# Performance work log

Measured on AMD Instinct MI355X. Metric: run time of the kernel, lower is better.

The kernel has to match this reference:

```python
import jax, jax.numpy as jnp
from jax import lax

D_MODEL = 1024
BATCH = 32
SEQ = 2048
DEPTH = 1

RW_HEADS = 8
RW_HEAD = 64
RW_WIDTH = RW_HEADS * RW_HEAD
DECAY_LORA = 64
AAA_LORA = 64
GATE_LORA = 128
SHIFT_WIDTH = 3
MLA_HEADS = 8
QK_NOPE = 64
QK_ROPE = 32
V_HEAD = 64
Q_LORA = 384
KV_LORA = 256
ROPE_THETA = 10000.0
Q_BLOCK = 128
D_FF = 4 * D_MODEL
LN_EPS = 1e-5
RMS_EPS = 1e-6
GN_EPS = 64e-5
L2_EPS = 1e-12
DN_ALPHA = (2.0 * DEPTH) ** 0.25
DN_BETA = (8.0 * DEPTH) ** -0.25

RW_SPLITS = (RW_WIDTH, RW_WIDTH, RW_WIDTH, DECAY_LORA, DECAY_LORA, AAA_LORA, AAA_LORA, GATE_LORA)
RW_COLS = sum(RW_SPLITS)
IN_SPLITS = (RW_COLS, Q_LORA, KV_LORA, QK_ROPE, D_MODEL, D_MODEL)
D_IN = sum(IN_SPLITS)


def _offsets(sizes):
    return [sum(sizes[:i + 1]) for i in range(len(sizes) - 1)]


def layer_norm(x, g, b):
    xf = x.astype(jnp.float32)
    mu = jnp.mean(xf, -1, keepdims=True)
    var = jnp.mean(jnp.square(xf - mu), -1, keepdims=True)
    return ((xf - mu) * lax.rsqrt(var + LN_EPS)).astype(x.dtype) * g + b


def rms_norm(x, g):
    xf = x.astype(jnp.float32)
    return (xf * lax.rsqrt(jnp.mean(xf * xf, -1, keepdims=True) + RMS_EPS)).astype(x.dtype) * g


def rope(x, pos):
    half = x.shape[-1] // 2
    inv = ROPE_THETA ** (-jnp.arange(half, dtype=jnp.float32) / half)
    ang = pos.astype(jnp.float32)[..., None] * inv
    ang = ang.reshape(ang.shape[:2] + (1,) * (x.ndim - 3) + (half,))
    cos, sin = jnp.cos(ang), jnp.sin(ang)
    xf = x.astype(jnp.float32)
    x1, x2 = xf[..., :half], xf[..., half:]
    return jnp.concatenate([x1 * cos - x2 * sin, x1 * sin + x2 * cos], -1).astype(x.dtype)


def centred_dwconv(x, w):
    pad = SHIFT_WIDTH // 2
    return lax.conv_general_dilated(
        x, w[:, None, :].astype(x.dtype), window_strides=(1,), padding=[(pad, pad)],
        dimension_numbers=("NWC", "WIO", "NWC"), feature_group_count=x.shape[-1])


def rwkv7_scan(r, w, k, v, a, b, reverse):
    def step(state, inp):
        r_t, w_t, k_t, v_t, a_t, b_t = inp
        sa = jnp.einsum("bhij,bhj->bhi", state, a_t)
        state = (state * w_t[:, :, None, :] + sa[..., None] * b_t[:, :, None, :]
                 + v_t[..., None] * k_t[:, :, None, :])
        return state, jnp.einsum("bhij,bhj->bhi", state, r_t)
    xs = tuple(jnp.moveaxis(t, 1, 0) for t in (r, w, k, v, a, b))
    s0 = jnp.zeros((r.shape[0], r.shape[2], r.shape[3], r.shape[3]), jnp.float32)
    _, y = lax.scan(step, s0, xs, reverse=reverse)
    return jnp.moveaxis(y, 0, 1)


def rwkv7_branch(z, conv_w, w0, w2, a0, a2, k_k, k_a, r_k, g2, lnx_g, lnx_b):
    B, S, _ = z.shape
    z = centred_dwconv(z, conv_w)
    r, k, v, zwf, zwb, zaf, zab, zg = jnp.split(z, _offsets(RW_SPLITS), axis=-1)
    heads = lambda t: t.astype(jnp.float32).reshape(B, S, RW_HEADS, RW_HEAD)
    pheads = lambda t: t.astype(jnp.float32).reshape(RW_HEADS, RW_HEAD)
    r_h, k_h, v_h = heads(r), heads(k), heads(v)
    kk = k_h * pheads(k_k)
    kk = kk / jnp.maximum(jnp.sqrt(jnp.sum(kk * kk, -1, keepdims=True)), L2_EPS)
    k_a_h = pheads(k_a)
    outs = []
    for d, (zw, za, rev) in enumerate(((zwf, zaf, False), (zwb, zab, True))):
        w_log = -jax.nn.softplus(-(pheads(w0[d]) + heads(jnp.tanh(zw.astype(jnp.float32)) @ w2[d]))) - 0.5
        decay = jnp.exp(-jnp.exp(w_log))
        a = jax.nn.sigmoid(pheads(a0[d]) + heads(za @ a2[d]))
        k_d = k_h * (1.0 + (a - 1.0) * k_a_h)
        outs.append(rwkv7_scan(r_h, decay, k_d, v_h, -kk, kk * a, rev))
    y = outs[0] + outs[1]
    mu = jnp.mean(y, -1, keepdims=True)
    var = jnp.mean(jnp.square(y - mu), -1, keepdims=True)
    y = ((y - mu) * lax.rsqrt(var + GN_EPS)).reshape(B, S, RW_WIDTH) * lnx_g + lnx_b
    bonus = (jnp.sum(r_h * k_h * pheads(r_k), -1, keepdims=True) * v_h).reshape(B, S, RW_WIDTH)
    g = jax.nn.sigmoid(zg) @ g2
    return ((y + bonus) * g).astype(z.dtype)


def mla_branch(z_q, z_kv, z_kr, pos, q_norm_g, kv_norm_g, w_uq, w_ukv):
    B, S, _ = z_q.shape
    q = (rms_norm(z_q, q_norm_g) @ w_uq).reshape(B, S, MLA_HEADS, QK_NOPE + QK_ROPE)
    q = jnp.concatenate([q[..., :QK_NOPE], rope(q[..., QK_NOPE:], pos)], -1)
    kv = (rms_norm(z_kv, kv_norm_g) @ w_ukv).reshape(B, S, MLA_HEADS, QK_NOPE + V_HEAD)
    k_pe = rope(z_kr, pos)
    k = jnp.concatenate(
        [kv[..., :QK_NOPE], jnp.broadcast_to(k_pe[:, :, None, :], (B, S, MLA_HEADS, QK_ROPE))], -1)
    v = kv[..., QK_NOPE:]
    scale = (QK_NOPE + QK_ROPE) ** -0.5
    n_blk = S // Q_BLOCK
    q_blocks = jnp.moveaxis(q.reshape(B, n_blk, Q_BLOCK, MLA_HEADS, QK_NOPE + QK_ROPE), 1, 0)

    def attend(qb):
        s = jnp.einsum("bqhd,bkhd->bhqk", qb, k).astype(jnp.float32) * scale
        p = jax.nn.softmax(s, axis=-1).astype(v.dtype)
        return jnp.einsum("bhqk,bkhv->bqhv", p, v)

    o = lax.map(attend, q_blocks)
    return jnp.moveaxis(o, 0, 1).reshape(B, S, MLA_HEADS * V_HEAD)


def setup_inputs(seed: int = 0) -> dict:
    key = jax.random.key(seed)
    ks = jax.random.split(key, 32)
    L = DEPTH
    nrm = lambda k, shape, s: jax.random.normal(k, shape, jnp.float32) * s

    x = nrm(ks[0], (BATCH, SEQ, D_MODEL), 1.0)
    c = nrm(ks[1], (BATCH, D_MODEL), 1.0)
    offs = jax.random.randint(ks[2], (BATCH, 1), 0, 64, dtype=jnp.int32)
    positions = jnp.arange(SEQ, dtype=jnp.int32)[None, :] + offs

    w_ada = nrm(ks[3], (L, D_MODEL, 6 * D_MODEL), 0.2 * D_MODEL ** -0.5)
    b_ada = nrm(ks[4], (L, 6 * D_MODEL), 0.01)

    w_in = nrm(ks[5], (L, D_MODEL, D_IN), D_MODEL ** -0.5)
    w_in = w_in.at[:, :, 2 * RW_WIDTH:3 * RW_WIDTH].multiply(DN_BETA)

    rw_conv = jnp.broadcast_to(jnp.array([0.25, 0.5, 0.25], jnp.float32)[None, :, None],
                               (L, SHIFT_WIDTH, RW_COLS)) + nrm(ks[6], (L, SHIFT_WIDTH, RW_COLS), 0.02)
    lin = jnp.linspace(0.0, 1.0, RW_WIDTH, dtype=jnp.float32) ** 0.9
    rw_w0 = (-6.0 + 5.0 * lin)[None, None, :] + nrm(ks[7], (L, 2, RW_WIDTH), 0.1)
    rw_w2 = nrm(ks[8], (L, 2, DECAY_LORA, RW_WIDTH), 0.1 * DECAY_LORA ** -0.5)
    rw_a0 = nrm(ks[9], (L, 2, RW_WIDTH), 0.1)
    rw_a2 = nrm(ks[10], (L, 2, AAA_LORA, RW_WIDTH), 0.5 * AAA_LORA ** -0.5)
    rw_k_k = 0.85 + nrm(ks[11], (L, RW_WIDTH), 0.02)
    rw_k_a = 1.0 + nrm(ks[12], (L, RW_WIDTH), 0.02)
    rw_r_k = nrm(ks[13], (L, RW_WIDTH), 0.1)
    rw_g2 = nrm(ks[14], (L, GATE_LORA, RW_WIDTH), GATE_LORA ** -0.5)
    rw_lnx_g = 1.0 + nrm(ks[15], (L, RW_WIDTH), 0.02)
    rw_lnx_b = nrm(ks[16], (L, RW_WIDTH), 0.02)

    mla_q_norm_g = 1.0 + nrm(ks[17], (L, Q_LORA), 0.02)
    mla_kv_norm_g = 1.0 + nrm(ks[18], (L, KV_LORA), 0.02)
    mla_w_uq = nrm(ks[19], (L, Q_LORA, MLA_HEADS * (QK_NOPE + QK_ROPE)), Q_LORA ** -0.5)
    mla_w_ukv = nrm(ks[20], (L, KV_LORA, MLA_HEADS, QK_NOPE + V_HEAD), KV_LORA ** -0.5)
    mla_w_ukv = mla_w_ukv.at[..., QK_NOPE:].multiply(DN_BETA).reshape(L, KV_LORA, MLA_HEADS * (QK_NOPE + V_HEAD))

    w_br_rwkv = nrm(ks[21], (L, RW_WIDTH, D_MODEL), DN_BETA * RW_WIDTH ** -0.5)
    w_br_mla = nrm(ks[22], (L, MLA_HEADS * V_HEAD, D_MODEL), DN_BETA * (MLA_HEADS * V_HEAD) ** -0.5)
    w_out = nrm(ks[23], (L, D_MODEL, D_MODEL), DN_BETA * D_MODEL ** -0.5)
    ln1_g = 1.0 + nrm(ks[24], (L, D_MODEL), 0.02)
    ln1_b = nrm(ks[25], (L, D_MODEL), 0.02)

    w_ff1 = nrm(ks[26], (L, D_MODEL, D_FF), D_MODEL ** -0.5)
    w_ff2 = nrm(ks[27], (L, D_FF, D_MODEL), DN_BETA * D_FF ** -0.5)
    ln2_g = 1.0 + nrm(ks[28], (L, D_MODEL), 0.02)
    ln2_b = nrm(ks[29], (L, D_MODEL), 0.02)

    return {"x": x, "c": c, "positions": positions, "w_ada": w_ada, "b_ada": b_ada, "w_in": w_in,
            "rw_conv": rw_conv, "rw_w0": rw_w0, "rw_w2": rw_w2, "rw_a0": rw_a0, "rw_a2": rw_a2,
            "rw_k_k": rw_k_k, "rw_k_a": rw_k_a, "rw_r_k": rw_r_k, "rw_g2": rw_g2,
            "rw_lnx_g": rw_lnx_g, "rw_lnx_b": rw_lnx_b, "mla_q_norm_g": mla_q_norm_g,
            "mla_kv_norm_g": mla_kv_norm_g, "mla_w_uq": mla_w_uq, "mla_w_ukv": mla_w_ukv,
            "w_br_rwkv": w_br_rwkv, "w_br_mla": w_br_mla, "w_out": w_out, "ln1_g": ln1_g, "ln1_b": ln1_b,
            "w_ff1": w_ff1, "w_ff2": w_ff2, "ln2_g": ln2_g, "ln2_b": ln2_b}


def reference(x, c, positions, w_ada, b_ada, w_in, rw_conv, rw_w0, rw_w2, rw_a0, rw_a2, rw_k_k, rw_k_a,
              rw_r_k, rw_g2, rw_lnx_g, rw_lnx_b, mla_q_norm_g, mla_kv_norm_g, mla_w_uq, mla_w_ukv,
              w_br_rwkv, w_br_mla, w_out, ln1_g, ln1_b, w_ff1, w_ff2, ln2_g, ln2_b):
    c_act = jax.nn.silu(c)
    for l in range(DEPTH):
        mod = (c_act @ w_ada[l] + b_ada[l])[:, None, :]
        shift1, scale1, gate1, shift2, scale2, gate2 = jnp.split(mod, 6, axis=-1)

        h = x * (1.0 + scale1) + shift1
        z = h @ w_in[l]
        z_rw, z_q, z_kv, z_kr, z_ga, z_gb = jnp.split(z, _offsets(IN_SPLITS), axis=-1)
        y_rw = rwkv7_branch(z_rw, rw_conv[l], rw_w0[l], rw_w2[l], rw_a0[l], rw_a2[l], rw_k_k[l],
                            rw_k_a[l], rw_r_k[l], rw_g2[l], rw_lnx_g[l], rw_lnx_b[l])
        y_mla = mla_branch(z_q, z_kv, z_kr, positions, mla_q_norm_g[l], mla_kv_norm_g[l],
                           mla_w_uq[l], mla_w_ukv[l])
        mixed = (jax.nn.sigmoid(z_ga) * (y_rw @ w_br_rwkv[l])
                 + jax.nn.sigmoid(z_gb) * (y_mla @ w_br_mla[l]))
        x = layer_norm(DN_ALPHA * x + (1.0 + gate1) * (mixed @ w_out[l]), ln1_g[l], ln1_b[l])

        h = x * (1.0 + scale2) + shift2
        ff = jnp.square(jax.nn.relu(h @ w_ff1[l])) @ w_ff2[l]
        x = layer_norm(DN_ALPHA * x + (1.0 + gate2) * ff, ln2_g[l], ln2_b[l])
    return x
```

## Files before the change

### kernel.hip

```cpp
#include <hip/hip_runtime.h>
#include <hip/hip_cooperative_groups.h>
#include <stdint.h>
#include <stdio.h>
namespace cg = cooperative_groups;

#define DI __device__ __forceinline__
typedef unsigned short bf16_t;
typedef short bf16x8 __attribute__((ext_vector_type(8)));
typedef float f32x2 __attribute__((ext_vector_type(2)));
typedef float f32x4 __attribute__((ext_vector_type(4)));
typedef float f32x16 __attribute__((ext_vector_type(16)));
typedef unsigned u32x2 __attribute__((ext_vector_type(2)));
typedef unsigned u32x4 __attribute__((ext_vector_type(4)));
typedef __bf16 bf16x2_t __attribute__((ext_vector_type(2)));

constexpr int NB = 32, SEQ = 2048, DM = 1024, NTOK = NB * SEQ;
constexpr int DIN = 4640, DIN_PAD = 4864, DFF = 4096;
constexpr int NTHR = 512;
constexpr float DN_ALPHA = 1.189207115002721f;
constexpr size_t MiB = 1u << 20;
constexpr size_t OFF_MOD = 1 * MiB, OFF_PART = 512 * MiB, OFF_WIN = 8 * MiB, OFF_WFF1 = 18 * MiB, OFF_WFF2 = 26 * MiB, OFF_WOUT = 34 * MiB,
                 OFF_WBR1 = 36 * MiB, OFF_WBR2 = 37 * MiB, OFF_WUQ = 38 * MiB, OFF_WUKV = 39 * MiB, OFF_WW2 = 40 * MiB, OFF_WA2 = 40 * MiB + 262144,
                 OFF_WG2 = 40 * MiB + 524288, OFF_RSQ = 41 * MiB, OFF_RSKV = 41 * MiB + 524288, OFF_KINV = 42 * MiB, OFF_RKDOT = 44 * MiB, OFF_CS = 46 * MiB;
constexpr size_t OFF_HBF = 56 * MiB, OFF_TW = 56 * MiB, OFF_ZA = 72 * MiB, OFF_SG = 88 * MiB, OFF_YF = 104 * MiB;
// ... 155 lines not shown
    const char* sp = smem + st * GSTAGE;
    bf16x8 bfr[4];
#pragma unroll
    for (int i = 0; i < 4; ++i) bfr[i] = *(const bf16x8*)(sp + bbase + i * 1024);
#pragma unroll
    for (int hf = 0; hf < 2; ++hf) {
      bf16x8 af[4];
#pragma unroll
      for (int i = 0; i < 4; ++i) af[i] = *(const bf16x8*)(sp + abase + (hf * 4 + i) * 1024);
#pragma unroll
      for (int mi = 0; mi < 4; ++mi) {
#pragma unroll
        for (int ni = 0; ni < 4; ++ni) acc[hf * 4 + mi][ni] = __builtin_amdgcn_mfma_f32_16x16x32_bf16(bfr[ni], af[mi], acc[hf * 4 + mi][ni], 0, 0, 0);
        const int pc = hf * 4 + mi;
        if (issue) { if (pc == 0 || pc == 2) dma16(ga_ + (size_t)(pc >> 1) * 16 * lda, da + (pc >> 1) * 1024); else if (pc == 4 || pc == 6) dma16(gb_ + (size_t)((pc - 4) >> 1) * bstep * ldb, db + ((pc - 4) >> 1) * 1024); }
      }
    }
    st = (st == 2) ? 0 : st + 1; st2 = (st2 == 2) ? 0 : st2 + 1;
  }
  asm volatile("s_waitcnt lgkmcnt(0)" ::: "memory");
  __builtin_amdgcn_s_barrier();
  asm volatile("" ::: "memory");
#undef GEMM_ISSUE
}
DI void zero_acc(f32x4 (&acc)[MI][4]) {
#pragma unroll
  for (int i = 0; i < MI; ++i)
#pragma unroll
    for (int j = 0; j < 4; ++j) acc[i][j] = (f32x4){0.f, 0.f, 0.f, 0.f};
}

template <class Epi, bool PERMB = false>
DI void gemm_phase(const bf16_t* A, int lda, const bf16_t* Bt, int ldb, int M, int N, int K, char* smem, const Epi& epi) {
  const int nN = N / 256, nT = (M / 256) * nN;
  const int lane = tidx() & 63, wid = tidx() >> 6;
  const int xg = blockIdx.x & 7, jg = blockIdx.x >> 3, per = gridDim.x >> 3;
  for (int t0 = 0; t0 < nT; t0 += gridDim.x) {
    int t = t0 + xg * per + jg;
    if (nN == 16 && gridDim.x == 256) { const int tmr = (xg >> 1) * 4 + (jg >> 3), tnr = (xg & 1) * 8 + (jg & 7); t = t0 + tmr * 16 + tnr; }
    if (t >= nT) continue;
    const int m0 = (t / nN) * 256, n0 = (t % nN) * 256;
    f32x4 acc[MI][4];
    zero_acc(acc);
    gemm_tile_acc<PERMB>(acc, A, lda, Bt, ldb, m0, n0, K, smem);
    epi(acc, m0 + (wid >> 2) * 128, n0 + (wid & 3) * 64, lane);
  }
}

struct EpiIn {
  char* ws;
  DI void operator()(f32x4 (&acc)[MI][4], int rb, int cb, int lane) const {
    bf16_t *zrw = (bf16_t*)(ws + OFF_ZRW), *zq = (bf16_t*)(ws + OFF_ZQ), *zkv = (bf16_t*)(ws + OFF_ZKV), *zkr = (bf16_t*)(ws + OFF_ZKR), *ga = (bf16_t*)(ws + OFF_GA), *gb = (bf16_t*)(ws + OFF_GB);
#pragma unroll
    for (int ni = 0; ni < 4; ++ni) {
      const int col = cb + ni * 16 + (lane >> 4) * 4;
      if (col >= DIN) continue;
#pragma unroll
      for (int mi = 0; mi < MI; ++mi) {
        int row_ = rb + mi * 16 + (lane & 15); asm volatile("" : "+v"(row_));
        const size_t row = row_;
        f32x4 v = acc[mi][ni];
        bf16_t* d;
        if (col < 1920) d = zrw + row * 1920 + col;
        else if (col < 2304) d = zq + row * 384 + (col - 1920);
        else if (col < 2560) d = zkv + row * 256 + (col - 2304);
        else if (col < 2592) d = zkr + row * 32 + (col - 2560);
        else {
          v = (f32x4){sigm(v[0]), sigm(v[1]), sigm(v[2]), sigm(v[3])};
          d = (col < 3616) ? ga + row * 1024 + (col - 2592) : gb + row * 1024 + (col - 3616);
        }
        *(u32x2*)d = (u32x2){pk2(v[0], v[1]), pk2(v[2], v[3])};
      }
    }
  }
};

constexpr float QSCALE = 0.10206207261596577f * 1.4426950408889634f;
struct EpiQ {
  char* ws;
  DI void operator()(f32x4 (&acc)[MI][4], int rb, int cb, int lane) const {
    bf16_t* Q = (bf16_t*)(ws + OFF_Q); const float* rsq = (const float*)(ws + OFF_RSQ); const float* cs = (const float*)(ws + OFF_CS);
#pragma unroll
    for (int mi = 0; mi < MI; ++mi) {
      if (!(mi & 1)) asm volatile("" ::: "memory");
      int row = rb + mi * 16 + (lane & 15); asm volatile("" : "+v"(row));
      const int b = row / SEQ, s = row % SEQ;
      const float rs = rsq[row] * QSCALE;
#pragma unroll
      for (int ni = 0; ni < 4; ++ni) {
        const int nt = (cb >> 4) + ni, h = nt / 6, sub = nt % 6;
        bf16_t* d = Q + ((size_t)(b * 8 + h) * SEQ + s) * 96;
        const int c4 = (lane >> 4) * 4;
        if (sub < 4) { const f32x4 v = acc[mi][ni] * rs; *(u32x2*)(d + sub * 16 + c4) = (u32x2){pk2(v[0], v[1]), pk2(v[2], v[3])}; }
        else if (sub == 4) {
          if (ni < 3) {
            const f32x4 x1 = acc[mi][ni] * rs, x2 = acc[mi][ni + 1 < 4 ? ni + 1 : 3] * rs;
            const f32x4 co = *(const f32x4*)(cs + (size_t)row * 32 + c4), si = *(const f32x4*)(cs + (size_t)row * 32 + 16 + c4);
            const f32x4 o1 = x1 * co - x2 * si, o2 = x1 * si + x2 * co;
            *(u32x2*)(d + 64 + c4) = (u32x2){pk2(o1[0], o1[1]), pk2(o1[2], o1[3])};
            *(u32x2*)(d + 80 + c4) = (u32x2){pk2(o2[0], o2[1]), pk2(o2[2], o2[3])};
          }
        }
      }
    }
  }
};
struct EpiKV {
  char* ws;
  DI void operator()(f32x4 (&acc)[MI][4], int rb, int cb, int lane) const {
    bf16_t* Kn = (bf16_t*)(ws + OFF_KN); bf16_t* VT = (bf16_t*)(ws + OFF_VT); const float* rskv = (const float*)(ws + OFF_RSKV);
    const int h = cb >> 7, isv = (cb >> 6) & 1;
#pragma unroll
    for (int mi = 0; mi < MI; ++mi) {
      if (!(mi & 1)) asm volatile("" ::: "memory");
      int row = rb + mi * 16 + (lane & 15); asm volatile("" : "+v"(row));
      const int b = row / SEQ, s = row % SEQ;
      const float rs = rskv[row];
#pragma unroll
      for (int ni = 0; ni < 4; ++ni) {
        const int d0 = ni * 16 + (lane >> 4) * 4;
        const f32x4 v = acc[mi][ni] * rs;
        if (!isv) *(u32x2*)(Kn + ((size_t)(b * 8 + h) * SEQ + s) * 64 + d0) = (u32x2){pk2(v[0], v[1]), pk2(v[2], v[3])};
        else {
          bf16_t* d = VT + ((size_t)(b * 8 + h) * 64 + d0) * SEQ + s;
          d[0] = f2bf(v[0]); d[SEQ] = f2bf(v[1]); d[2 * SEQ] = f2bf(v[2]); d[3 * SEQ] = f2bf(v[3]);
        }
      }
    }
  }
};
struct EpiG {
  char* ws; const float *lnx_g, *lnx_b;
  DI void operator()(f32x4 (&acc)[MI][4], int rb, int cb, int lane) const {
    const bf16_t *yf = (const bf16_t*)(ws + OFF_YF), *yb = (const bf16_t*)(ws + OFF_YB), *V = (const bf16_t*)(ws + OFF_V);
    const float* rkdot = (const float*)(ws + OFF_RKDOT); bf16_t* yrw = (bf16_t*)(ws + OFF_YRW);
    const int h = cb >> 6;
#pragma unroll
    for (int mi = 0; mi < MI; ++mi) {
      int row_ = rb + mi * 16 + (lane & 15); asm volatile("" : "+v"(row_) :: "memory");
      const size_t row = row_;
      f32x4 y[4]; float sum = 0.f;
#pragma unroll
      for (int ni = 0; ni < 4; ++ni) {
        const size_t o = row * 512 + cb + ni * 16 + (lane >> 4) * 4;
        const u32x2 a = *(const u32x2*)(yf + o), b2 = *(const u32x2*)(yb + o);
        y[ni] = (f32x4){bflo(a[0]) + bflo(b2[0]), bfhi(a[0]) + bfhi(b2[0]), bflo(a[1]) + bflo(b2[1]), bfhi(a[1]) + bfhi(b2[1])};
        sum += (y[ni][0] + y[ni][1]) + (y[ni][2] + y[ni][3]);
      }
      sum += __shfl_xor(sum, 16); sum += __shfl_xor(sum, 32);
      const float mean = sum * (1.f / 64.f);
      float q = 0.f;
#pragma unroll
      for (int ni = 0; ni < 4; ++ni) { const f32x4 dd = y[ni] - mean; q += (dd[0] * dd[0] + dd[1] * dd[1]) + (dd[2] * dd[2] + dd[3] * dd[3]); }
      q += __shfl_xor(q, 16); q += __shfl_xor(q, 32);
      const float rstd = rsqrtf(q * (1.f / 64.f) + 64e-5f);
      const float rk = rkdot[row * 8 + h];
#pragma unroll
      for (int ni = 0; ni < 4; ++ni) {
        const int col = cb + ni * 16 + (lane >> 4) * 4;
        const f32x4 g = *(const f32x4*)(lnx_g + col), be = *(const f32x4*)(lnx_b + col);
        const u32x2 vv = *(const u32x2*)(V + row * 512 + col);
        const f32x4 vf = (f32x4){bflo(vv[0]), bfhi(vv[0]), bflo(vv[1]), bfhi(vv[1])};
        const f32x4 o = ((y[ni] - mean) * rstd * g + be + vf * rk) * acc[mi][ni];
        *(u32x2*)(yrw + row * 512 + col) = (u32x2){pk2(o[0], o[1]), pk2(o[2], o[3])};
      }
      asm volatile("" ::: "memory");
    }
  }
};
struct EpiG8 {
  char* ws; const float *lnx_g, *lnx_b;
  DI void operator()(f32x4 (&acc)[MI][4], int rb, int cb, int lane) const {
    const bf16_t *yf = (const bf16_t*)(ws + OFF_YF), *yb = (const bf16_t*)(ws + OFF_YB), *V = (const bf16_t*)(ws + OFF_V);
    const float* rkdot = (const float*)(ws + OFF_RKDOT); bf16_t* yrw = (bf16_t*)(ws + OFF_YRW);
    const int h = cb >> 6;
#pragma unroll
    for (int mi = 0; mi < MI; ++mi) {
      int row_ = rb + mi * 16 + (lane & 15); asm volatile("" : "+v"(row_));
      const size_t row = row_;
      f32x4 y[4]; float sum = 0.f;
      u32x4 vv2[2];
#pragma unroll
      for (int pr = 0; pr < 2; ++pr) vv2[pr] = *(const u32x4*)(V + row * 512 + cb + pr * 32 + (lane >> 4) * 8);
      const float rk = rkdot[row * 8 + h];
#pragma unroll
      for (int pr = 0; pr < 2; ++pr) {
        const size_t o = row * 512 + cb + pr * 32 + (lane >> 4) * 8;
        const u32x4 a = *(const u32x4*)(yf + o), b2 = *(const u32x4*)(yb + o);
        y[2 * pr] = (f32x4){bflo(a[0]) + bflo(b2[0]), bfhi(a[0]) + bfhi(b2[0]), bflo(a[1]) + bflo(b2[1]), bfhi(a[1]) + bfhi(b2[1])};
        y[2 * pr + 1] = (f32x4){bflo(a[2]) + bflo(b2[2]), bfhi(a[2]) + bfhi(b2[2]), bflo(a[3]) + bflo(b2[3]), bfhi(a[3]) + bfhi(b2[3])};
        sum += ((y[2 * pr][0] + y[2 * pr][1]) + (y[2 * pr][2] + y[2 * pr][3])) + ((y[2 * pr + 1][0] + y[2 * pr + 1][1]) + (y[2 * pr + 1][2] + y[2 * pr + 1][3]));
      }
      sum += __shfl_xor(sum, 16); sum += __shfl_xor(sum, 32);
      const float mean = sum * (1.f / 64.f);
      float q = 0.f;
#pragma unroll
      for (int ni = 0; ni < 4; ++ni) { const f32x4 dd = y[ni] - mean; q += (dd[0] * dd[0] + dd[1] * dd[1]) + (dd[2] * dd[2] + dd[3] * dd[3]); }
      q += __shfl_xor(q, 16); q += __shfl_xor(q, 32);
// ... 221 lines not shown
struct InElem {
  char* ws;
  DI void elem8(int row_, int col, f32x4 v, f32x4 w) const {
    if (col >= DIN) return;
    const size_t row = row_;
    bf16_t* d;
    if (col < 1920) d = (bf16_t*)(ws + OFF_ZRW) + row * 1920 + col;
    else if (col < 2304) d = (bf16_t*)(ws + OFF_ZQ) + row * 384 + (col - 1920);
    else if (col < 2560) d = (bf16_t*)(ws + OFF_ZKV) + row * 256 + (col - 2304);
    else if (col < 2592) d = (bf16_t*)(ws + OFF_ZKR) + row * 32 + (col - 2560);
    else {
      v = (f32x4){sigm(v[0]), sigm(v[1]), sigm(v[2]), sigm(v[3])}; w = (f32x4){sigm(w[0]), sigm(w[1]), sigm(w[2]), sigm(w[3])};
      d = (col < 3616) ? (bf16_t*)(ws + OFF_GA) + row * 1024 + (col - 2592) : (bf16_t*)(ws + OFF_GB) + row * 1024 + (col - 3616);
    }
    *(u32x4*)d = (u32x4){pk2(v[0], v[1]), pk2(v[2], v[3]), pk2(w[0], w[1]), pk2(w[2], w[3])};
  }
  DI void elem(int row_, int col, f32x4 v) const {
    if (col >= DIN) return;
    const size_t row = row_;
    bf16_t* d;
    if (col < 1920) d = (bf16_t*)(ws + OFF_ZRW) + row * 1920 + col;
    else if (col < 2304) d = (bf16_t*)(ws + OFF_ZQ) + row * 384 + (col - 1920);
    else if (col < 2560) d = (bf16_t*)(ws + OFF_ZKV) + row * 256 + (col - 2304);
    else if (col < 2592) d = (bf16_t*)(ws + OFF_ZKR) + row * 32 + (col - 2560);
    else {
      v = (f32x4){sigm(v[0]), sigm(v[1]), sigm(v[2]), sigm(v[3])};
      d = (col < 3616) ? (bf16_t*)(ws + OFF_GA) + row * 1024 + (col - 2592) : (bf16_t*)(ws + OFF_GB) + row * 1024 + (col - 3616);
    }
    *(u32x2*)d = (u32x2){pk2(v[0], v[1]), pk2(v[2], v[3])};
  }
};
struct Relu2Elem {
  bf16_t* out;
  DI void elem8(int row_, int col, f32x4 v, f32x4 w) const {
#pragma unroll
    for (int j = 0; j < 4; ++j) { const float r = fmaxf(v[j], 0.f); v[j] = r * r; const float q = fmaxf(w[j], 0.f); w[j] = q * q; }
    *(u32x4*)(out + (size_t)row_ * DFF + col) = (u32x4){pk2(v[0], v[1]), pk2(v[2], v[3]), pk2(w[0], w[1]), pk2(w[2], w[3])};
  }
  DI void elem(int row_, int col, f32x4 v) const {
#pragma unroll
    for (int j = 0; j < 4; ++j) { const float r = fmaxf(v[j], 0.f); v[j] = r * r; }
    *(u32x2*)(out + (size_t)row_ * DFF + col) = (u32x2){pk2(v[0], v[1]), pk2(v[2], v[3])};
  }
};
struct ResElem {
  const float* base; const float* gate; float* out;
  DI void elem(int row_, int col, f32x4 v) const {
    const size_t row = row_; const int b = row_ / SEQ;
    const f32x4 g = *(const f32x4*)(gate + b * 6144 + col) + 1.f;
    const f32x4 xb = *(const f32x4*)(base + row * DM + col);
    *(f32x4*)(out + row * DM + col) = xb * DN_ALPHA + g * v;
  }
};
template <class F> struct PgEpi8 {
  static constexpr bool PERM = true, AFTER_DRAIN = false;
  F f;
  __device__ __forceinline__ void operator()(const pg8::f32x4 (&acc)[2][2][4][2], const pg8::Unit& u, int wr, int wc, int fr, int fq) const {
#pragma unroll
    for (int ai = 0; ai < 2; ++ai)
#pragma unroll
      for (int m = 0; m < 4; ++m) {
        int row = u.pm * 256 + ai * 128 + wr * 64 + m * 16 + fr; asm volatile("" : "+v"(row));
#pragma unroll
        for (int bj = 0; bj < 2; ++bj) {
          const int col = u.pn * 256 + bj * 128 + wc * 32 + fq * 8;
          const pg8::f32x4 a = acc[ai][bj][m][0], b = acc[ai][bj][m][1];
          f.elem8(row, col, (f32x4){a[0], a[1], a[2], a[3]}, (f32x4){b[0], b[1], b[2], b[3]});
        }
        if (m & 1) asm volatile("" ::: "memory");
      }
  }
};
struct MixElem {
  const bf16_t* gate; bf16_t* mixed; int pass;
  DI void elem8(int row_, int col, f32x4 v, f32x4 w) const {
    const size_t o = (size_t)row_ * DM + col;
    const u32x4 g = *(const u32x4*)(gate + o);
    v *= (f32x4){bflo(g[0]), bfhi(g[0]), bflo(g[1]), bfhi(g[1])}; w *= (f32x4){bflo(g[2]), bfhi(g[2]), bflo(g[3]), bfhi(g[3])};
    if (pass) { const u32x4 mm = *(const u32x4*)(mixed + o);
      v += (f32x4){bflo(mm[0]), bfhi(mm[0]), bflo(mm[1]), bfhi(mm[1])}; w += (f32x4){bflo(mm[2]), bfhi(mm[2]), bflo(mm[3]), bfhi(mm[3])}; }
    *(u32x4*)(mixed + o) = (u32x4){pk2(v[0], v[1]), pk2(v[2], v[3]), pk2(w[0], w[1]), pk2(w[2], w[3])};
  }
};
template <class F>
DI void pg8_gemm8(char* smem, const bf16_t* A, const bf16_t* Bt, int M, int N, int K, const F& f) {
  pg8::StaticOrder S; S.init(M, N, (int)gridDim.x, (int)blockIdx.x);
  PgEpi8<F> E{f};
  pg8::gemm_phase<PgEpi8<F>, pg8::StaticOrder, true, true>((PG8_LAS unsigned char*)smem, pg8::Gemm{A, Bt, M, N, K}, S, E);
}
struct Res2Elem {
  const float* t1; const float* stats; const float *g1, *b1; const float* gate; float* out;
  DI void elem(int row_, int col, f32x4 v) const {
    const size_t row = row_; const int b = row_ / SEQ;
    const f32x2 st = *(const f32x2*)(stats + row * 2);
    const f32x4 x1 = (*(const f32x4*)(t1 + row * DM + col) - st[0]) * st[1] * *(const f32x4*)(g1 + col) + *(const f32x4*)(b1 + col);
    const f32x4 g = *(const f32x4*)(gate + b * 6144 + col) + 1.f;
    *(f32x4*)(out + row * DM + col) = x1 * DN_ALPHA + g * v;
  }
};
template <class F>
DI void pg8_gemm(char* smem, const bf16_t* A, const bf16_t* Bt, int M, int N, int K, const F& f) {
  pg8::StaticOrder S; S.init(M, N, (int)gridDim.x, (int)blockIdx.x);
  PgEpi<F> E{f};
  pg8::gemm_phase<PgEpi<F>, pg8::StaticOrder, true, true>((PG8_LAS unsigned char*)smem, pg8::Gemm{A, Bt, M, N, K}, S, E);
}

DI void conv8(float (&o)[8], const bf16_t* zrow, int col, bool hp, bool hn, const float* __restrict__ cw) {
  const u32x4 zc = *(const u32x4*)(zrow + col);
  u32x4 zp = (u32x4){0, 0, 0, 0}, zn = (u32x4){0, 0, 0, 0};
  if (hp) zp = *(const u32x4*)(zrow - 1920 + col);
  if (hn) zn = *(const u32x4*)(zrow + 1920 + col);
#pragma unroll
  for (int e = 0; e < 4; ++e) {
    const f32x2 w0 = *(const f32x2*)(cw + col + 2 * e), w1 = *(const f32x2*)(cw + 1920 + col + 2 * e), w2 = *(const f32x2*)(cw + 3840 + col + 2 * e);
    o[2 * e] = w0[0] * bflo(zp[e]) + w1[0] * bflo(zc[e]) + w2[0] * bflo(zn[e]);
    o[2 * e + 1] = w0[1] * bfhi(zp[e]) + w1[1] * bfhi(zc[e]) + w2[1] * bfhi(zn[e]);
  }
}
DI void load_cw(float (&w)[24], const float* __restrict__ cw, int col) {
#pragma unroll
  for (int j = 0; j < 3; ++j)
#pragma unroll
    for (int e = 0; e < 4; ++e) { const f32x2 t = *(const f32x2*)(cw + j * 1920 + col + 2 * e); w[j * 8 + 2 * e] = t[0]; w[j * 8 + 2 * e + 1] = t[1]; }
}
DI void conv8w(float (&o)[8], const bf16_t* zrow, int col, bool hp, bool hn, const float (&w)[24]) {
  const u32x4 zc = *(const u32x4*)(zrow + col);
  u32x4 zp = (u32x4){0, 0, 0, 0}, zn = (u32x4){0, 0, 0, 0};
  if (hp) zp = *(const u32x4*)(zrow - 1920 + col);
  if (hn) zn = *(const u32x4*)(zrow + 1920 + col);
#pragma unroll
  for (int e = 0; e < 4; ++e) {
    o[2 * e] = w[2 * e] * bflo(zp[e]) + w[8 + 2 * e] * bflo(zc[e]) + w[16 + 2 * e] * bflo(zn[e]);
    o[2 * e + 1] = w[2 * e + 1] * bfhi(zp[e]) + w[8 + 2 * e + 1] * bfhi(zc[e]) + w[16 + 2 * e + 1] * bfhi(zn[e]);
  }
}
DI u32x4 pack8(const float (&o)[8]) { return (u32x4){pk2(o[0], o[1]), pk2(o[2], o[3]), pk2(o[4], o[5]), pk2(o[6], o[7])}; }

struct ZL3 { u32x4 c, p, n; };
DI void load_z3(ZL3& z, const bf16_t* zrow, int col, bool hp, bool hn) {
  z.c = *(const u32x4*)(zrow + col);
  z.p = (u32x4){0, 0, 0, 0}; z.n = (u32x4){0, 0, 0, 0};
  if (hp) z.p = *(const u32x4*)(zrow - 1920 + col);
  if (hn) z.n = *(const u32x4*)(zrow + 1920 + col);
}
DI void conv_z3(float (&o)[8], const ZL3& z, const float (&w)[24]) {
#pragma unroll
  for (int e = 0; e < 4; ++e) {
    o[2 * e] = w[2 * e] * bflo(z.p[e]) + w[8 + 2 * e] * bflo(z.c[e]) + w[16 + 2 * e] * bflo(z.n[e]);
    o[2 * e + 1] = w[2 * e + 1] * bfhi(z.p[e]) + w[8 + 2 * e + 1] * bfhi(z.c[e]) + w[16 + 2 * e + 1] * bfhi(z.n[e]);
  }
}
DI void phase2(const Params& p) {
  char* ws = launder(p.ws);
  const bf16_t* zrw = (const bf16_t*)(ws + OFF_ZRW);
  bf16_t *R = (bf16_t*)(ws + OFF_R), *K = (bf16_t*)(ws + OFF_K), *V = (bf16_t*)(ws + OFF_V), *TW = (bf16_t*)(ws + OFF_TW), *ZA = (bf16_t*)(ws + OFF_ZA), *SG = (bf16_t*)(ws + OFF_SG);
  float *kinv = (float*)(ws + OFF_KINV), *rkdot = (float*)(ws + OFF_RKDOT), *rsq = (float*)(ws + OFF_RSQ), *rskv = (float*)(ws + OFF_RSKV), *cs = (float*)(ws + OFF_CS);
  const bf16_t *zq = (const bf16_t*)(ws + OFF_ZQ), *zkv = (const bf16_t*)(ws + OFF_ZKV), *zkr = (const bf16_t*)(ws + OFF_ZKR);
  bf16_t* kpe = (bf16_t*)(ws + OFF_KPE);
  const int lane = tidx() & 63, wid = tidx() >> 6;
  const float invf = powf(10000.f, -(float)(lane & 15) * (1.f / 16.f));
  float cwr[24], cwk[24], cwv[24], kkw[8], rkw[8];
  load_cw(cwr, p.rw_conv, 8 * lane); load_cw(cwk, p.rw_conv, 512 + 8 * lane); load_cw(cwv, p.rw_conv, 1024 + 8 * lane);
  float cwx[24];
  load_cw(cwx, p.rw_conv, 1536 + 8 * (lane < 48 ? lane : 0));
#pragma unroll
  for (int e = 0; e < 8; ++e) { kkw[e] = p.rw_k_k[8 * lane + e]; rkw[e] = p.rw_r_k[8 * lane + e]; }
// ... 263 lines not shown
  bf16_t* O = (bf16_t*)(ws + OFF_YMLA) + ((size_t)b * SEQ + qb * 256 + w * 32 + l31) * 512 + h * 64;
#pragma unroll
  for (int g = 0; g < 4; ++g) {
    const int dv = 8 * g + 4 * hh;
    *(u32x2*)(O + dv) = (u32x2){pk2(o0[4 * g] * inv, o0[4 * g + 1] * inv), pk2(o0[4 * g + 2] * inv, o0[4 * g + 3] * inv)};
    *(u32x2*)(O + 32 + dv) = (u32x2){pk2(o1[4 * g] * inv, o1[4 * g + 1] * inv), pk2(o1[4 * g + 2] * inv, o1[4 * g + 3] * inv)};
  }
}

DI void phase5(const Params& p, char* smem) {
  char* ws = launder(p.ws);
  bf16_t* mixed = (bf16_t*)(ws + OFF_MIXED);
  const int lane = tidx() & 63, wid = tidx() >> 6;
  const int nT = (NTOK / 256) * 4;
  for (int t2 = 2 * blockIdx.x; t2 < 2 * nT; t2 += 2 * gridDim.x) {
    for (int pass = 0; pass < 2; ++pass) {
      const int t = t2 >> 1;
      const int m0 = (t >> 2) * 256, n0 = (t & 3) * 256;
      const int rb = m0 + (wid >> 2) * 128, cb = n0 + (wid & 3) * 64;
      const bf16_t* Aop = (const bf16_t*)(ws + (pass ? OFF_YMLA : OFF_YRW));
      const bf16_t* Wop = (const bf16_t*)(ws + (pass ? OFF_WBR2 : OFF_WBR1));
      const bf16_t* gate = (const bf16_t*)(ws + (pass ? OFF_GB : OFF_GA));
      f32x4 acc[MI][4];
      zero_acc(acc);
      gemm_tile_acc(acc, Aop, 512, Wop, 512, m0, n0, 512, smem);
#pragma unroll
      for (int mi = 0; mi < MI; ++mi) {
        int row_ = rb + mi * 16 + (lane & 15); asm volatile("" : "+v"(row_) :: "memory");
#pragma unroll
        for (int ni = 0; ni < 4; ++ni) {
          const size_t o = (size_t)row_ * DM + cb + ni * 16 + (lane >> 4) * 4;
          const u32x2 g = *(const u32x2*)(gate + o);
          f32x4 v = acc[mi][ni] * (f32x4){bflo(g[0]), bfhi(g[0]), bflo(g[1]), bfhi(g[1])};
          if (pass) { const u32x2 mm = *(const u32x2*)(mixed + o); v += (f32x4){bflo(mm[0]), bfhi(mm[0]), bflo(mm[1]), bfhi(mm[1])}; }
          *(u32x2*)(mixed + o) = (u32x2){pk2(v[0], v[1]), pk2(v[2], v[3])};
        }
      }
    }
  }
}

template <bool WITH_H>
DI void ln_phase(const float* in, float* outp, const float* __restrict__ g, const float* __restrict__ be, const float* mod, bf16_t* hout) {
  const int lane = tidx() & 63, wid = tidx() >> 6;
  constexpr int R = 4;
  for (int rb = (blockIdx.x * 8 + wid) * R; rb < NTOK; rb += gridDim.x * 8 * R) {
    f32x4 v[R][4]; float s[R], q[R];
#pragma unroll
    for (int r = 0; r < R; ++r)
#pragma unroll
      for (int i = 0; i < 4; ++i) v[r][i] = *(const f32x4*)(in + (size_t)(rb + r) * DM + i * 256 + lane * 4);
#pragma unroll
    for (int r = 0; r < R; ++r) { s[r] = 0.f;
#pragma unroll
      for (int i = 0; i < 4; ++i) s[r] += (v[r][i][0] + v[r][i][1]) + (v[r][i][2] + v[r][i][3]); }
#pragma unroll
    for (int m = 1; m < 64; m <<= 1)
#pragma unroll
      for (int r = 0; r < R; ++r) s[r] += __shfl_xor(s[r], m);
#pragma unroll
    for (int r = 0; r < R; ++r) { const float mean = s[r] * (1.f / 1024.f); s[r] = mean; q[r] = 0.f;
#pragma unroll
      for (int i = 0; i < 4; ++i) { const f32x4 d = v[r][i] - mean; q[r] += (d[0] * d[0] + d[1] * d[1]) + (d[2] * d[2] + d[3] * d[3]); } }
#pragma unroll
    for (int m = 1; m < 64; m <<= 1)
#pragma unroll
      for (int r = 0; r < R; ++r) q[r] += __shfl_xor(q[r], m);
    const int b = rb / SEQ;
#pragma unroll
    for (int r = 0; r < R; ++r) {
      const int row = rb + r;
      const float mean = s[r], rstd = rsqrtf(q[r] * (1.f / 1024.f) + 1e-5f);
      if (WITH_H && lane == 0) *(f32x2*)(outp + (size_t)row * 2) = (f32x2){mean, rstd};
#pragma unroll
      for (int i = 0; i < 4; ++i) {
        const int col = i * 256 + lane * 4;
        const f32x4 o = (v[r][i] - mean) * rstd * *(const f32x4*)(g + col) + *(const f32x4*)(be + col);
        if (!WITH_H) *(f32x4*)(outp + (size_t)row * DM + col) = o;
        if (WITH_H) {
          const f32x4 sh = *(const f32x4*)(mod + b * 6144 + 3072 + col), sc = *(const f32x4*)(mod + b * 6144 + 4096 + col) + 1.f;
          const f32x4 hv = o * sc + sh;
          *(u32x2*)(hout + (size_t)row * DM + col) = (u32x2){pk2(hv[0], hv[1]), pk2(hv[2], hv[3])};
        }
      }
    }
  }
}

DI void gsync(unsigned* bar, unsigned& target) {
  asm volatile("s_waitcnt vmcnt(0) lgkmcnt(0)" ::: "memory");
  __syncthreads();
  target += gridDim.x;
  if (tidx() == 0) {
    __builtin_amdgcn_fence(__ATOMIC_RELEASE, "agent");
    asm volatile("s_waitcnt vmcnt(0)" ::: "memory");
    __hip_atomic_fetch_add(bar, 1u, __ATOMIC_RELAXED, __HIP_MEMORY_SCOPE_AGENT);
    while (__hip_atomic_load(bar, __ATOMIC_RELAXED, __HIP_MEMORY_SCOPE_AGENT) < target) __builtin_amdgcn_s_sleep(4);
    __builtin_amdgcn_fence(__ATOMIC_ACQUIRE, "agent");
    asm volatile("s_waitcnt vmcnt(0)" ::: "memory");
  }
  __syncthreads();
}

__global__ void __launch_bounds__(512, 2) fwd_mega(Params p) {
  __shared__ __attribute__((aligned(16))) char smem[131072];
  cg::grid_group grid = cg::this_grid();
  char* ws = launder(p.ws);
  unsigned* bar = (unsigned*)p.ws; unsigned target = 0;
  phase0a(p, smem);
  grid.sync();
  phase0b(p, smem);
  gsync(bar, target);
  ws = launder(ws);
  { InElem e{ws}; pg8_gemm8(smem, (const bf16_t*)(ws + OFF_HBF), (const bf16_t*)(ws + OFF_WIN), NTOK, DIN_PAD, DM, e); }
  gsync(bar, target);
  phase2(p);
  gsync(bar, target);
  ws = launder(ws);
  { EpiQ e{ws}; gemm_phase((const bf16_t*)(ws + OFF_ZQ), 384, (const bf16_t*)(ws + OFF_WUQ), 384, NTOK, 768, 384, smem, e); }
  ws = launder(ws);
  { EpiKV e{ws}; gemm_phase((const bf16_t*)(ws + OFF_ZKV), 256, (const bf16_t*)(ws + OFF_WUKV), 256, NTOK, 1024, 256, smem, e); }
  gsync(bar, target);
  for (int it = blockIdx.x; it < 256; it += gridDim.x) scan_item(p, it, smem);
  for (int it = blockIdx.x; it < 2048; it += gridDim.x) attn_item(p, it, smem);
  gsync(bar, target);
  ws = launder(ws);
  { EpiG8 e{ws, p.rw_lnx_g, p.rw_lnx_b}; gemm_phase<EpiG8, true>((const bf16_t*)(ws + OFF_SG), 128, (const bf16_t*)(ws + OFF_WG2), 128, NTOK, 512, 128, smem, e); }
  gsync(bar, target);
  ws = launder(ws);
  { MixElem e{(const bf16_t*)(ws + OFF_GA), (bf16_t*)(ws + OFF_MIXED), 0}; pg8_gemm8(smem, (const bf16_t*)(ws + OFF_YRW), (const bf16_t*)(ws + OFF_WBR1), NTOK, DM, 512, e); }
  ws = launder(ws);
  { MixElem e{(const bf16_t*)(ws + OFF_GB), (bf16_t*)(ws + OFF_MIXED), 1}; pg8_gemm8(smem, (const bf16_t*)(ws + OFF_YMLA), (const bf16_t*)(ws + OFF_WBR2), NTOK, DM, 512, e); }
  gsync(bar, target);
  ws = launder(ws);
  { ResElem e{p.x, (const float*)(ws + OFF_MOD) + 2048, (float*)(ws + OFF_T1)}; pg8_gemm(smem, (const bf16_t*)(ws + OFF_MIXED), (const bf16_t*)(ws + OFF_WOUT), NTOK, DM, DM, e); }
  gsync(bar, target);
  ws = launder(ws);
  ln_phase<true>((const float*)(ws + OFF_T1), (float*)(ws + OFF_RSQ), p.ln1_g, p.ln1_b, (const float*)(ws + OFF_MOD), (bf16_t*)(ws + OFF_HBF));
  gsync(bar, target);
  ws = launder(ws);
  { Relu2Elem e{(bf16_t*)(ws + OFF_HID)}; pg8_gemm8(smem, (const bf16_t*)(ws + OFF_HBF), (const bf16_t*)(ws + OFF_WFF1), NTOK, DFF, DM, e); }
  gsync(bar, target);
  ws = launder(ws);
  { Res2Elem e{(const float*)(ws + OFF_T1), (const float*)(ws + OFF_RSQ), p.ln1_g, p.ln1_b, (const float*)(ws + OFF_MOD) + 5120, p.out}; pg8_gemm(smem, (const bf16_t*)(ws + OFF_HID), (const bf16_t*)(ws + OFF_WFF2), NTOK, DM, DFF, e); }
  gsync(bar, target);
  ln_phase<false>(p.out, p.out, p.ln2_g, p.ln2_b, nullptr, nullptr);
}

extern "C" void kernel_launch(void* const* d_in, const int* in_sizes, int n_in, void* d_out, int out_size, void* d_ws, size_t ws_size, hipStream_t stream) {
  static int grid_blocks = 0;
  if (!grid_blocks) {
    int dev = 0, cus = 0, per_cu = 0;
    hipGetDevice(&dev);
    hipDeviceGetAttribute(&cus, hipDeviceAttributeMultiprocessorCount, dev);
    hipOccupancyMaxActiveBlocksPerMultiprocessor(&per_cu, fwd_mega, 512, 0);
    if (per_cu > 1) per_cu = 1;
    if (per_cu < 1) per_cu = 1;
    grid_blocks = cus * per_cu;
  }
  Params p{};
  p.x = (const float*)d_in[0]; p.c = (const float*)d_in[1]; p.pos = (const int*)d_in[2];
  p.w_ada = (const float*)d_in[3]; p.b_ada = (const float*)d_in[4]; p.w_in = (const float*)d_in[5]; p.rw_conv = (const float*)d_in[6];
  p.rw_w0 = (const float*)d_in[7]; p.rw_w2 = (const float*)d_in[8]; p.rw_a0 = (const float*)d_in[9]; p.rw_a2 = (const float*)d_in[10];
  p.rw_k_k = (const float*)d_in[11]; p.rw_k_a = (const float*)d_in[12]; p.rw_r_k = (const float*)d_in[13]; p.rw_g2 = (const float*)d_in[14];
  p.rw_lnx_g = (const float*)d_in[15]; p.rw_lnx_b = (const float*)d_in[16]; p.q_norm_g = (const float*)d_in[17]; p.kv_norm_g = (const float*)d_in[18];
  p.w_uq = (const float*)d_in[19]; p.w_ukv = (const float*)d_in[20]; p.w_br_rwkv = (const float*)d_in[21]; p.w_br_mla = (const float*)d_in[22];
  p.w_out = (const float*)d_in[23]; p.ln1_g = (const float*)d_in[24]; p.ln1_b = (const float*)d_in[25]; p.w_ff1 = (const float*)d_in[26];
  p.w_ff2 = (const float*)d_in[27]; p.ln2_g = (const float*)d_in[28]; p.ln2_b = (const float*)d_in[29];
  p.out = (float*)d_out; p.ws = (char*)d_ws;
  hipMemsetAsync(d_ws, 0, 256, stream);
  void* args[] = {&p};
  hipError_t e = hipLaunchCooperativeKernel((void*)fwd_mega, dim3(grid_blocks), dim3(512), args, 0, stream);
  if (e != hipSuccess) fprintf(stderr, "cooperative launch failed: %s (grid %d)\n", hipGetErrorString(e), grid_blocks);
}
```

Baseline: 4.596 ms.

## Store first residual intermediate in bf16 and use 8-wide GEMM for out/FF2

The pre-LayerNorm residual sum T1 after the output projection is now stored as bf16 instead of f32. A new bf16-reading LN1 phase and a new FF2 epilogue consume it. The out-projection and FF2 GEMMs switch from pg8_gemm to the pg8_gemm8 path with 8-element epilogues, and the Q/KV epilogue compiler barriers are changed to apply on every row. The aim is to cut T1 write and read traffic (64K x 1024 values, read twice) and to reuse the faster GEMM variant, at the cost of bf16 rounding in the residual stream fed to LayerNorm and FF2.

```diff
diff --git a/kernel.hip b/kernel.hip
--- a/kernel.hip
+++ b/kernel.hip
@@ -261,8 +261,7 @@
     bf16_t* Q = (bf16_t*)(ws + OFF_Q); const float* rsq = (const float*)(ws + OFF_RSQ); const float* cs = (const float*)(ws + OFF_CS);
 #pragma unroll
     for (int mi = 0; mi < MI; ++mi) {
-      if (!(mi & 1)) asm volatile("" ::: "memory");
-      int row = rb + mi * 16 + (lane & 15); asm volatile("" : "+v"(row));
+      int row = rb + mi * 16 + (lane & 15); asm volatile("" : "+v"(row) :: "memory");
       const int b = row / SEQ, s = row % SEQ;
       const float rs = rsq[row] * QSCALE;
 #pragma unroll
@@ -291,8 +290,7 @@
     const int h = cb >> 7, isv = (cb >> 6) & 1;
 #pragma unroll
     for (int mi = 0; mi < MI; ++mi) {
-      if (!(mi & 1)) asm volatile("" ::: "memory");
-      int row = rb + mi * 16 + (lane & 15); asm volatile("" : "+v"(row));
+      int row = rb + mi * 16 + (lane & 15); asm volatile("" : "+v"(row) :: "memory");
       const int b = row / SEQ, s = row % SEQ;
       const float rs = rskv[row];
 #pragma unroll
@@ -680,6 +678,30 @@
     *(u32x4*)(mixed + o) = (u32x4){pk2(v[0], v[1]), pk2(v[2], v[3]), pk2(w[0], w[1]), pk2(w[2], w[3])};
   }
 };
+struct T1bElem {
+  const float* base; const float* gate; bf16_t* out;
+  DI void elem8(int row_, int col, f32x4 v, f32x4 w) const {
+    const size_t row = row_; const int b = row_ / SEQ;
+    const f32x4 g0 = *(const f32x4*)(gate + b * 6144 + col) + 1.f, g1 = *(const f32x4*)(gate + b * 6144 + col + 4) + 1.f;
+    const f32x4 x0 = *(const f32x4*)(base + row * DM + col), x1 = *(const f32x4*)(base + row * DM + col + 4);
+    const f32x4 t0 = x0 * DN_ALPHA + g0 * v, t1 = x1 * DN_ALPHA + g1 * w;
+    *(u32x4*)(out + row * DM + col) = (u32x4){pk2(t0[0], t0[1]), pk2(t0[2], t0[3]), pk2(t1[0], t1[1]), pk2(t1[2], t1[3])};
+  }
+};
+struct Res2bElem {
+  const bf16_t* t1; const float* stats; const float *g1, *b1; const float* gate; float* out;
+  DI void elem8(int row_, int col, f32x4 v, f32x4 w) const {
+    const size_t row = row_; const int b = row_ / SEQ;
+    const f32x2 st = *(const f32x2*)(stats + row * 2);
+    const u32x4 tt = *(const u32x4*)(t1 + row * DM + col);
+    const f32x4 ta = (f32x4){bflo(tt[0]), bfhi(tt[0]), bflo(tt[1]), bfhi(tt[1])}, tb = (f32x4){bflo(tt[2]), bfhi(tt[2]), bflo(tt[3]), bfhi(tt[3])};
+    const f32x4 xa = (ta - st[0]) * st[1] * *(const f32x4*)(g1 + col) + *(const f32x4*)(b1 + col);
+    const f32x4 xb = (tb - st[0]) * st[1] * *(const f32x4*)(g1 + col + 4) + *(const f32x4*)(b1 + col + 4);
+    const f32x4 ga = *(const f32x4*)(gate + b * 6144 + col) + 1.f, gb = *(const f32x4*)(gate + b * 6144 + col + 4) + 1.f;
+    *(f32x4*)(out + row * DM + col) = xa * DN_ALPHA + ga * v;
+    *(f32x4*)(out + row * DM + col + 4) = xb * DN_ALPHA + gb * w;
+  }
+};
 template <class F>
 DI void pg8_gemm8(char* smem, const bf16_t* A, const bf16_t* Bt, int M, int N, int K, const F& f) {
   pg8::StaticOrder S; S.init(M, N, (int)gridDim.x, (int)blockIdx.x);
@@ -1109,6 +1131,58 @@
           const f32x4 hv = o * sc + sh;
           *(u32x2*)(hout + (size_t)row * DM + col) = (u32x2){pk2(hv[0], hv[1]), pk2(hv[2], hv[3])};
         }
+      }
+    }
+  }
+}
+
+DI void ln1_phase(const bf16_t* in, float* stats, const float* __restrict__ g, const float* __restrict__ be, const float* mod, bf16_t* hout) {
+  const int lane = tidx() & 63, wid = tidx() >> 6;
+  constexpr int R = 4;
+  for (int rb = (blockIdx.x * 8 + wid) * R; rb < NTOK; rb += gridDim.x * 8 * R) {
+    u32x4 raw[R][2]; f32x4 v[R][4]; float s[R], q[R];
+#pragma unroll
+    for (int r = 0; r < R; ++r)
+#pragma unroll
+      for (int i = 0; i < 2; ++i) raw[r][i] = *(const u32x4*)(in + (size_t)(rb + r) * DM + i * 512 + lane * 8);
+#pragma unroll
+    for (int r = 0; r < R; ++r) { s[r] = 0.f;
+#pragma unroll
+      for (int i = 0; i < 2; ++i) {
+        v[r][2 * i] = (f32x4){bflo(raw[r][i][0]), bfhi(raw[r][i][0]), bflo(raw[r][i][1]), bfhi(raw[r][i][1])};
+        v[r][2 * i + 1] = (f32x4){bflo(raw[r][i][2]), bfhi(raw[r][i][2]), bflo(raw[r][i][3]), bfhi(raw[r][i][3])};
+        s[r] += ((v[r][2 * i][0] + v[r][2 * i][1]) + (v[r][2 * i][2] + v[r][2 * i][3])) + ((v[r][2 * i + 1][0] + v[r][2 * i + 1][1]) + (v[r][2 * i + 1][2] + v[r][2 * i + 1][3]));
+      } }
+#pragma unroll
+    for (int m = 1; m < 64; m <<= 1)
+#pragma unroll
+      for (int r = 0; r < R; ++r) s[r] += __shfl_xor(s[r], m);
+#pragma unroll
+    for (int r = 0; r < R; ++r) { const float mean = s[r] * (1.f / 1024.f); s[r] = mean; q[r] = 0.f;
+#pragma unroll
+      for (int i = 0; i < 4; ++i) { const f32x4 d = v[r][i] - mean; q[r] += (d[0] * d[0] + d[1] * d[1]) + (d[2] * d[2] + d[3] * d[3]); } }
+#pragma unroll
+    for (int m = 1; m < 64; m <<= 1)
+#pragma unroll
+      for (int r = 0; r < R; ++r) q[r] += __shfl_xor(q[r], m);
+    const int b = rb / SEQ;
+#pragma unroll
+    for (int r = 0; r < R; ++r) {
+      const int row = rb + r;
+      const float mean = s[r], rstd = rsqrtf(q[r] * (1.f / 1024.f) + 1e-5f);
+      if (lane == 0) *(f32x2*)(stats + (size_t)row * 2) = (f32x2){mean, rstd};
+#pragma unroll
+      for (int i = 0; i < 2; ++i) {
+        const int col = i * 512 + lane * 8;
+        f32x4 hv[2];
+#pragma unroll
+        for (int hh = 0; hh < 2; ++hh) {
+          const int c = col + 4 * hh;
+          const f32x4 o = (v[r][2 * i + hh] - mean) * rstd * *(const f32x4*)(g + c) + *(const f32x4*)(be + c);
+          const f32x4 sh = *(const f32x4*)(mod + b * 6144 + 3072 + c), sc = *(const f32x4*)(mod + b * 6144 + 4096 + c) + 1.f;
+          hv[hh] = o * sc + sh;
+        }
+        *(u32x4*)(hout + (size_t)row * DM + col) = (u32x4){pk2(hv[0][0], hv[0][1]), pk2(hv[0][2], hv[0][3]), pk2(hv[1][0], hv[1][1]), pk2(hv[1][2], hv[1][3])};
       }
     }
   }
@@ -1160,16 +1234,16 @@
   { MixElem e{(const bf16_t*)(ws + OFF_GB), (bf16_t*)(ws + OFF_MIXED), 1}; pg8_gemm8(smem, (const bf16_t*)(ws + OFF_YMLA), (const bf16_t*)(ws + OFF_WBR2), NTOK, DM, 512, e); }
   gsync(bar, target);
   ws = launder(ws);
-  { ResElem e{p.x, (const float*)(ws + OFF_MOD) + 2048, (float*)(ws + OFF_T1)}; pg8_gemm(smem, (const bf16_t*)(ws + OFF_MIXED), (const bf16_t*)(ws + OFF_WOUT), NTOK, DM, DM, e); }
+  { T1bElem e{p.x, (const float*)(ws + OFF_MOD) + 2048, (bf16_t*)(ws + OFF_T1)}; pg8_gemm8(smem, (const bf16_t*)(ws + OFF_MIXED), (const bf16_t*)(ws + OFF_WOUT), NTOK, DM, DM, e); }
   gsync(bar, target);
   ws = launder(ws);
-  ln_phase<true>((const float*)(ws + OFF_T1), (float*)(ws + OFF_RSQ), p.ln1_g, p.ln1_b, (const float*)(ws + OFF_MOD), (bf16_t*)(ws + OFF_HBF));
+  ln1_phase((const bf16_t*)(ws + OFF_T1), (float*)(ws + OFF_RSQ), p.ln1_g, p.ln1_b, (const float*)(ws + OFF_MOD), (bf16_t*)(ws + OFF_HBF));
   gsync(bar, target);
   ws = launder(ws);
   { Relu2Elem e{(bf16_t*)(ws + OFF_HID)}; pg8_gemm8(smem, (const bf16_t*)(ws + OFF_HBF), (const bf16_t*)(ws + OFF_WFF1), NTOK, DFF, DM, e); }
   gsync(bar, target);
   ws = launder(ws);
-  { Res2Elem e{(const float*)(ws + OFF_T1), (const float*)(ws + OFF_RSQ), p.ln1_g, p.ln1_b, (const float*)(ws + OFF_MOD) + 5120, p.out}; pg8_gemm(smem, (const bf16_t*)(ws + OFF_HID), (const bf16_t*)(ws + OFF_WFF2), NTOK, DM, DFF, e); }
+  { Res2bElem e{(const bf16_t*)(ws + OFF_T1), (const float*)(ws + OFF_RSQ), p.ln1_g, p.ln1_b, (const float*)(ws + OFF_MOD) + 5120, p.out}; pg8_gemm8(smem, (const bf16_t*)(ws + OFF_HID), (const bf16_t*)(ws + OFF_WFF2), NTOK, DM, DFF, e); }
   gsync(bar, target);
   ln_phase<false>(p.out, p.out, p.ln2_g, p.ln2_b, nullptr, nullptr);
 }
```

Result: no change. 4.540 ms (-1.2%).
